# Performance work log

Hardware: AMD Instinct MI355X
Metric: run time of the kernel (lower is better)

The kernel has to match this reference:

```python
"""One layer of a hybrid autoregressive decoder trunk (post-norm, DeepNorm residual scaling).

Token-mixing sub-layer (Griffin-style parallel branches with learned gates):
  h = x @ W_in + b_in  (one combined projection whose columns are partitioned into
      stick-breaking q/k/v, forgetting-attention q/k/v, per-head forget-gate logits,
      and two D_MODEL-wide branch gates)
  branch A: causal stick-breaking attention (8 heads, no softmax, no positions)
  branch B: causal forgetting attention, FoX (8 heads, cumulative log-forget bias)
  each branch projected to D_MODEL, merged by per-channel sigmoid gates, then W_out
  x <- LayerNorm(alpha * x + mix)
Channel-mixing sub-layer (ConvGLU / MixFFN style):
  a = gelu(causal_dwconv3(x @ W_gate)) * (x @ W_val);  x <- LayerNorm(alpha * x + a @ W_down)

Inputs: x (BATCH, SEQ, D_MODEL) float32 plus per-layer weights with leading DEPTH axis.
Output: (BATCH, SEQ, D_MODEL).
"""
import jax, jax.numpy as jnp
from jax import lax
import numpy as np

D_MODEL = 1024
BATCH = 16
SEQ = 4096
DEPTH = 1

HEAD_DIM = 64
N_HEADS_SB = 8
N_HEADS_FOX = 8
D_SB = N_HEADS_SB * HEAD_DIM
D_FOX = N_HEADS_FOX * HEAD_DIM
D_FF = 2816
CONV_WIDTH = 3
Q_BLOCK = 128
LN_EPS = 1e-5
DEEPNORM_ALPHA = (2.0 * DEPTH) ** 0.25
DEEPNORM_BETA = (8.0 * DEPTH) ** -0.25
FORGET_BIAS_MEAN = 3.0

SPLIT_SIZES = (D_SB, D_SB, D_SB, D_FOX, D_FOX, D_FOX, N_HEADS_FOX, D_MODEL, D_MODEL)
SPLIT_POINTS = tuple(int(v) for v in np.cumsum(SPLIT_SIZES)[:-1])
N_IN = int(sum(SPLIT_SIZES))


def layer_norm(x, g, b):
    xf = x.astype(jnp.float32)
    mean = jnp.mean(xf, axis=-1, keepdims=True)
    var = jnp.mean(jnp.square(xf - mean), axis=-1, keepdims=True)
    y = (xf - mean) * lax.rsqrt(var + LN_EPS)
    return (y * g.astype(jnp.float32) + b.astype(jnp.float32)).astype(x.dtype)


def split_heads(t, n_heads):
    b, s, _ = t.shape
    return t.reshape(b, s, n_heads, HEAD_DIM).transpose(0, 2, 1, 3)


def merge_heads(t):
    b, h, s, d = t.shape
    return t.transpose(0, 2, 1, 3).reshape(b, s, h * d)


def stick_breaking_attention(q, k, v):
    """q, k, v: (B, H, S, dh). A[t,s] = beta_ts * prod_{s<j<t} (1 - beta_tj), s < t."""
    seq = q.shape[2]
    scale = HEAD_DIM ** -0.5
    outs = []
    for i in range(seq // Q_BLOCK):
        end = (i + 1) * Q_BLOCK
        qb = q[:, :, i * Q_BLOCK:end]
        kb, vb = k[:, :, :end], v[:, :, :end]
        z = jnp.einsum('bhqd,bhkd->bhqk', qb, kb).astype(jnp.float32) * scale
        q_pos = jnp.arange(i * Q_BLOCK, end)
        k_pos = jnp.arange(end)
        strict = k_pos[None, :] < q_pos[:, None]
        log_beta = jax.nn.log_sigmoid(z)
        log_one_minus = jnp.where(strict, jax.nn.log_sigmoid(-z), 0.0)
        suffix = lax.cumsum(log_one_minus, axis=3, reverse=True) - log_one_minus
        weights = jnp.where(strict, jnp.exp(log_beta + suffix), 0.0)
        outs.append(jnp.einsum('bhqk,bhkd->bhqd', weights.astype(vb.dtype), vb))
    return jnp.concatenate(outs, axis=2)


def forgetting_attention(q, k, v, cum_log_f):
    """q, k, v: (B, H, S, dh); cum_log_f: (B, H, S) float32 = sum_{j<=t} log f_j.
    logit[t,s] = q_t.k_s/sqrt(d) + cum_log_f[t] - cum_log_f[s], s <= t, softmax over s."""
    seq = q.shape[2]
    scale = HEAD_DIM ** -0.5
    outs = []
    for i in range(seq // Q_BLOCK):
        end = (i + 1) * Q_BLOCK
        qb = q[:, :, i * Q_BLOCK:end]
        kb, vb = k[:, :, :end], v[:, :, :end]
        c_q = cum_log_f[:, :, i * Q_BLOCK:end]
        c_k = cum_log_f[:, :, :end]
        z = jnp.einsum('bhqd,bhkd->bhqk', qb, kb).astype(jnp.float32) * scale
        z = z + c_q[..., :, None] - c_k[..., None, :]
        q_pos = jnp.arange(i * Q_BLOCK, end)
        k_pos = jnp.arange(end)
        causal = k_pos[None, :] <= q_pos[:, None]
        p = jax.nn.softmax(jnp.where(causal, z, -jnp.inf), axis=-1)
        outs.append(jnp.einsum('bhqk,bhkd->bhqd', p.astype(vb.dtype), vb))
    return jnp.concatenate(outs, axis=2)


def causal_depthwise_conv(u, w_conv, b_conv):
    """u: (B, S, F); w_conv: (CONV_WIDTH, F) with last tap = current position."""
    seq = u.shape[1]
    u_pad = jnp.pad(u, ((0, 0), (CONV_WIDTH - 1, 0), (0, 0)))
    y = b_conv
    for tap in range(CONV_WIDTH):
        y = y + w_conv[tap] * u_pad[:, tap:tap + seq]
    return y


def setup_inputs(seed: int = 0) -> dict:
    key = jax.random.key(seed)
    ks = jax.random.split(key, 16)
    f32 = jnp.float32
    x = jax.random.normal(ks[0], (BATCH, SEQ, D_MODEL), f32)
    col_scale = np.ones((N_IN,), np.float32)
    bounds = (0,) + SPLIT_POINTS + (N_IN,)
    for idx in (2, 5):
        col_scale[bounds[idx]:bounds[idx + 1]] = DEEPNORM_BETA
    bias_offset = np.zeros((N_IN,), np.float32)
    bias_offset[bounds[6]:bounds[7]] = FORGET_BIAS_MEAN
    w_in = jax.random.normal(ks[1], (DEPTH, D_MODEL, N_IN), f32) * D_MODEL ** -0.5 * jnp.asarray(col_scale)
    b_in = 0.02 * jax.random.normal(ks[2], (DEPTH, N_IN), f32) + jnp.asarray(bias_offset)
    w_proj_sb = jax.random.normal(ks[3], (DEPTH, D_SB, D_MODEL), f32) * D_SB ** -0.5 * DEEPNORM_BETA
    w_proj_fox = jax.random.normal(ks[4], (DEPTH, D_FOX, D_MODEL), f32) * D_FOX ** -0.5 * DEEPNORM_BETA
    w_out = jax.random.normal(ks[5], (DEPTH, D_MODEL, D_MODEL), f32) * D_MODEL ** -0.5 * DEEPNORM_BETA
    ln1_g = 1.0 + 0.02 * jax.random.normal(ks[6], (DEPTH, D_MODEL), f32)
    ln1_b = 0.02 * jax.random.normal(ks[7], (DEPTH, D_MODEL), f32)
    w_up = jax.random.normal(ks[8], (DEPTH, D_MODEL, 2 * D_FF), f32) * D_MODEL ** -0.5
    w_conv = jax.random.normal(ks[9], (DEPTH, CONV_WIDTH, D_FF), f32) * CONV_WIDTH ** -0.5
    b_conv = 0.02 * jax.random.normal(ks[10], (DEPTH, D_FF), f32)
    w_down = jax.random.normal(ks[11], (DEPTH, D_FF, D_MODEL), f32) * D_FF ** -0.5 * DEEPNORM_BETA
    ln2_g = 1.0 + 0.02 * jax.random.normal(ks[12], (DEPTH, D_MODEL), f32)
    ln2_b = 0.02 * jax.random.normal(ks[13], (DEPTH, D_MODEL), f32)
    return {'x': x, 'w_in': w_in, 'b_in': b_in, 'w_proj_sb': w_proj_sb,
            'w_proj_fox': w_proj_fox, 'w_out': w_out, 'ln1_g': ln1_g, 'ln1_b': ln1_b,
            'w_up': w_up, 'w_conv': w_conv, 'b_conv': b_conv, 'w_down': w_down,
            'ln2_g': ln2_g, 'ln2_b': ln2_b}


def reference(x, w_in, b_in, w_proj_sb, w_proj_fox, w_out, ln1_g, ln1_b,
              w_up, w_conv, b_conv, w_down, ln2_g, ln2_b):
    for l in range(DEPTH):
        h = jnp.einsum('bsd,dn->bsn', x, w_in[l]) + b_in[l]
        q_sb, k_sb, v_sb, q_fx, k_fx, v_fx, f_logit, g_sb, g_fx = jnp.split(h, SPLIT_POINTS, axis=-1)
        o_sb = stick_breaking_attention(split_heads(q_sb, N_HEADS_SB),
                                        split_heads(k_sb, N_HEADS_SB),
                                        split_heads(v_sb, N_HEADS_SB))
        cum_log_f = lax.cumsum(jax.nn.log_sigmoid(f_logit.astype(jnp.float32)), axis=1)
        o_fx = forgetting_attention(split_heads(q_fx, N_HEADS_FOX),
                                    split_heads(k_fx, N_HEADS_FOX),
                                    split_heads(v_fx, N_HEADS_FOX),
                                    cum_log_f.transpose(0, 2, 1))
        y_sb = jnp.einsum('bse,ed->bsd', merge_heads(o_sb), w_proj_sb[l])
        y_fx = jnp.einsum('bse,ed->bsd', merge_heads(o_fx), w_proj_fox[l])
        merged = jax.nn.sigmoid(g_sb) * y_sb + jax.nn.sigmoid(g_fx) * y_fx
        mix = jnp.einsum('bsd,de->bse', merged, w_out[l])
        x = layer_norm(DEEPNORM_ALPHA * x + mix, ln1_g[l], ln1_b[l])
        u = jnp.einsum('bsd,df->bsf', x, w_up[l])
        u_gate, u_val = jnp.split(u, 2, axis=-1)
        a = jax.nn.gelu(causal_depthwise_conv(u_gate, w_conv[l], b_conv[l]), approximate=False) * u_val
        ffn = jnp.einsum('bsf,fd->bsd', a, w_down[l])
        x = layer_norm(DEEPNORM_ALPHA * x + ffn, ln2_g[l], ln2_b[l])
    return x
```

## Files before the change

kernel.hip:

```cpp
#include <hip/hip_runtime.h>
#include <hip/hip_cooperative_groups.h>
#include <hip/hip_bf16.h>
#include <cstdio>
#include <cstdint>
#include <cmath>
namespace cg = cooperative_groups;
__device__ __forceinline__ int fresh_tid() { int t = threadIdx.x; asm volatile("" : "+v"(t)); return t; }

constexpr int BATCH = 16, SEQ = 4096, DMODEL = 1024, MTOK = BATCH * SEQ;
constexpr int NIN_SRC = 5128, NIN = 5120, FF = 2816;
constexpr float DN_ALPHA = 1.189207115002721f, LN_EPS = 1e-5f;
constexpr float QSCALE2 = 0.125f * 1.4426950408889634f;
constexpr float LOG2E = 1.4426950408889634f;

namespace pg8 {
#define PG8_LAS __attribute__((address_space(3)))
typedef unsigned short bf16_t;
typedef short bf16x8 __attribute__((ext_vector_type(8)));
typedef float f32x4 __attribute__((ext_vector_type(4)));
typedef unsigned u32x4 __attribute__((ext_vector_type(4)));
constexpr int BM = 256, BK = 64, HALF = 128, HTB = HALF * BK * 2  , STAGE_BYTES = 8 * HTB, NXCD = 8, WGM = 8;

__host__ __device__ __forceinline__ int lds_byte(int r, int c) { const int st = (r >> 4) * 2 + (c >> 5), rr = r & 15, cc = c & 31, ob = rr * 64 + cc * 2; return st * 1024 + (ob ^ (((ob >> 9) & 1) << 5)); }
__host__ __device__ __forceinline__ void stage_rc(int b, int& R, int& C) { const int st = b / 1024, sb = b % 1024, swz = sb ^ (((sb >> 9) & 1) << 5); R = (st >> 1) * 16 + swz / 64; C = (st & 1) * 32 + (swz % 64) / 2; }
// ... 289 lines not shown
#undef PG8_BAR
#undef PG8_SCHED
}
}
namespace attn_body {
using bf16=__hip_bfloat16;
using bf16x8=__attribute__((ext_vector_type(8)))short;
using s16x4=__attribute__((ext_vector_type(4)))short;
using f32x16=__attribute__((ext_vector_type(16)))float;
using f32x4=__attribute__((ext_vector_type(4)))float;
using u32x4=__attribute__((ext_vector_type(4)))unsigned;
constexpr int NHEAD=8,SEQ=4096,D=64,DM=5120,DMO=1024;
constexpr int NW=8,QBLK=32,QB=QBLK*NW,KVBLK=64,NQB=SEQ/QB;
__device__ __forceinline__ int crow(int r,int hi){return (r&3)+8*(r>>2)+4*hi;}
#define SBAR() __builtin_amdgcn_sched_barrier(0)
__device__ __forceinline__ void cmask(f32x16&p0,f32x16&p1,int jb,int qrel,int hi){
  const float NEG=-INFINITY; int kb=64*jb+4*hi;
  #pragma unroll
  for(int r=0;r<16;++r){int kv=kb+(r&3)+8*(r>>2); if(kv>qrel)p0[r]=NEG; if(kv+32>qrel)p1[r]=NEG;}
}
constexpr int NSLOT=3, SLOTB=8192;
constexpr int LDS_K=0, LDS_V=NSLOT*SLOTB, LDS_WS=2*NSLOT*SLOTB, LDS_OST=LDS_WS+NW*64*4, LDS_CB=LDS_OST+NW*4096, LDS_BYTES=LDS_CB+SEQ*4;
__device__ __forceinline__ void glds16(const void*gsrc,unsigned lds_dst){unsigned keep;
  asm volatile("s_mov_b32 %0, m0\n\ts_mov_b32 m0, %2\n\ts_nop 0\n\tglobal_load_lds_dwordx4 %1, off\n\ts_mov_b32 m0, %0":"=&s"(keep):"v"(gsrc),"s"(lds_dst):"memory");}
__device__ __forceinline__ float max3f(float a,float b,float c){float r;asm("v_max3_f32 %0, %1, %2, %3":"=v"(r):"v"(a),"v"(b),"v"(c));return r;}
__device__ __forceinline__ float max2f(float a,float b){float r;asm("v_max_f32_e32 %0, %1, %2":"=v"(r):"v"(a),"v"(b));return r;}
__device__ __forceinline__ float fadd_s(float a,float b){float r;asm("v_add_f32_e32 %0, %1, %2":"=v"(r):"v"(a),"v"(b));return r;}
__device__ __forceinline__ float fsub_s(float a,float b){float r;asm("v_sub_f32_e32 %0, %1, %2":"=v"(r):"v"(a),"v"(b));return r;}
typedef float f32x2_t __attribute__((ext_vector_type(2))); typedef __bf16 bf16x2_t __attribute__((ext_vector_type(2)));
__device__ __forceinline__ unsigned cvtpk_s(float lo,float hi){f32x2_t v={lo,hi};bf16x2_t b=__builtin_convertvector(v,bf16x2_t);return __builtin_bit_cast(unsigned,b);}
#define WAIT_BAR(N) asm volatile("s_waitcnt vmcnt(" #N ") lgkmcnt(0)\n\ts_barrier":::"memory")

__device__ __forceinline__ void qkt(f32x16&p0,f32x16&p1,const char*Kslot,const bf16x8*qr,int r32,int hi){
  const char*kb=Kslot+hi*1024+r32*16;
  #pragma unroll
  for(int d0=0;d0<4;++d0){
    const bf16x8 b0=*reinterpret_cast<const bf16x8*>(kb+d0*2048);
    const bf16x8 b1=*reinterpret_cast<const bf16x8*>(kb+d0*2048+512);
    p0=__builtin_amdgcn_mfma_f32_32x32x16_bf16(b0,qr[d0],p0,0,0,0);p1=__builtin_amdgcn_mfma_f32_32x32x16_bf16(b1,qr[d0],p1,0,0,0);}
}
typedef __attribute__((address_space(3))) const char* lds_cptr;
typedef short v4i16_t __attribute__((ext_vector_type(4)));
__device__ __forceinline__ void kload8(bf16x8*kf,lds_cptr kp){
  kf[0]=*(const __attribute__((address_space(3))) bf16x8*)(kp);      kf[1]=*(const __attribute__((address_space(3))) bf16x8*)(kp+512);
  kf[2]=*(const __attribute__((address_space(3))) bf16x8*)(kp+2048); kf[3]=*(const __attribute__((address_space(3))) bf16x8*)(kp+2560);
  kf[4]=*(const __attribute__((address_space(3))) bf16x8*)(kp+4096); kf[5]=*(const __attribute__((address_space(3))) bf16x8*)(kp+4608);
  kf[6]=*(const __attribute__((address_space(3))) bf16x8*)(kp+6144); kf[7]=*(const __attribute__((address_space(3))) bf16x8*)(kp+6656);
}
__device__ __forceinline__ void kload2(bf16x8*kf,lds_cptr kp,int j){ kf[2*j]=*(const __attribute__((address_space(3))) bf16x8*)(kp+j*2048); kf[2*j+1]=*(const __attribute__((address_space(3))) bf16x8*)(kp+j*2048+512); }
__device__ __forceinline__ s16x4 vtr(lds_cptr p){ return __builtin_bit_cast(s16x4,__builtin_amdgcn_ds_read_tr16_b64_v4i16((__attribute__((address_space(3))) v4i16_t*)p)); }
__device__ __forceinline__ float rowmax(const f32x16&p0,const f32x16&p1){
  float a=max3f(p0[0],p0[1],p1[0]),b=max3f(p0[2],p0[3],p1[1]);a=max3f(a,p1[2],p1[3]);
  #pragma unroll
  for(int r=4;r<16;r+=4){a=max3f(a,p0[r],p0[r+1]);b=max3f(b,p0[r+2],p0[r+3]);a=max3f(a,p1[r],p1[r+1]);b=max3f(b,p1[r+2],p1[r+3]);}
  const float m=max2f(a,b);
  auto rr=__builtin_amdgcn_permlane32_swap(__float_as_uint(m),__float_as_uint(m),false,false);
  return max2f(__uint_as_float(rr[0]),__uint_as_float(rr[1]));
}
__device__ __forceinline__ void pv(f32x16*o,int vb,bf16x8 pa0,bf16x8 pa1,bf16x8 pa2,bf16x8 pa3){
  #pragma unroll
  for(int d0=0;d0<2;++d0){s16x4 lo[4],hi[4];
    #pragma unroll
    for(int ks=0;ks<4;++ks){
      asm volatile("ds_read_b64_tr_b16 %0,%1 offset:%c2":"=&v"(lo[ks]):"v"(vb),"i"(d0*4096+ks*1024):"memory");
      asm volatile("ds_read_b64_tr_b16 %0,%1 offset:%c2":"=&v"(hi[ks]):"v"(vb),"i"(d0*4096+ks*1024+512):"memory");}
    asm volatile("s_waitcnt lgkmcnt(0)":::"memory");SBAR();
    #define PK(k) (bf16x8){lo[k][0],lo[k][1],lo[k][2],lo[k][3],hi[k][0],hi[k][1],hi[k][2],hi[k][3]}
    o[d0]=__builtin_amdgcn_mfma_f32_32x32x16_bf16(pa0,PK(0),o[d0],0,0,0);
    o[d0]=__builtin_amdgcn_mfma_f32_32x32x16_bf16(pa1,PK(1),o[d0],0,0,0);
    o[d0]=__builtin_amdgcn_mfma_f32_32x32x16_bf16(pa2,PK(2),o[d0],0,0,0);
    o[d0]=__builtin_amdgcn_mfma_f32_32x32x16_bf16(pa3,PK(3),o[d0],0,0,0);
    #undef PK
  }
}
typedef __attribute__((address_space(3))) const f32x4* lds_f4ptr;
#define CBADD(P0,P1,t) do{ const lds_f4ptr cp_=(lds_f4ptr)(cbl+(t)*256); \
    _Pragma("unroll") for(int g_=0;g_<4;++g_){ const f32x4 a_=cp_[2*g_], b_=cp_[8+2*g_]; \
      P0[4*g_]+=a_[0]-mhat;P0[4*g_+1]+=a_[1]-mhat;P0[4*g_+2]+=a_[2]-mhat;P0[4*g_+3]+=a_[3]-mhat; \
      P1[4*g_]+=b_[0]-mhat;P1[4*g_+1]+=b_[1]-mhat;P1[4*g_+2]+=b_[2]-mhat;P1[4*g_+3]+=b_[3]-mhat; } }while(0)

#ifndef ATTN_STORE16
#define ATTN_STORE16(p,v) (*(u32x4*)(p)=(v))
#endif
template<int THRL> __device__ __forceinline__ void attn_unit(int b,int h,int qb,const bf16*Q,const bf16*__restrict__ K,const bf16*__restrict__ V,bf16*O,const float*__restrict__ cbg,char*shm){
  const int tid=fresh_tid(),lane=tid&63,r32=lane&31,hi=lane>>5; const int wid=__builtin_amdgcn_readfirstlane(tid>>6);
  const long rowbase=(long)b*SEQ; const int q0=qb*QB;
  const bf16*Qw=Q+(rowbase+q0+wid*QBLK)*DM+h*D;
  const bf16*Kh=K+rowbase*DM+h*D,*Vh=V+rowbase*DM+h*D;
  const unsigned lds0=(unsigned)(uintptr_t)shm;
  float*wsf=(float*)(shm+LDS_WS)+wid*64;
  { const f32x4*src=(const f32x4*)cbg; f32x4*dst=(f32x4*)(shm+LDS_CB); const int n4=(q0+QB)/4; for(int i=tid;i<n4;i+=NW*64)dst[i]=src[i]; }
  asm volatile("s_waitcnt vmcnt(0)":::"memory");
  const bf16*ksrc=Kh+(long)lane*DM+wid*8;
  const bf16*vsrc=Vh+(long)(16*(wid&3)+(lane>>2))*DM+(wid>>2)*32+(lane&3)*8;
  const unsigned kdst=lds0+LDS_K+wid*1024, vdst=lds0+LDS_V+wid*1024;
  #define DMA_K(t,slot) glds16(ksrc+(long)(t)*KVBLK*DM,(unsigned)__builtin_amdgcn_readfirstlane(kdst+(slot)))
  #define DMA_V(t,slot) glds16(vsrc+(long)(t)*KVBLK*DM,(unsigned)__builtin_amdgcn_readfirstlane(vdst+(slot)))
  const int vb0=(int)(lds0+LDS_V)+((lane>>4)&1)*32+(lane&3)*8+(4*hi+((lane&15)>>2))*64;
  const char*Kbase=shm+LDS_K; bf16x8 kf[8];
  const lds_cptr shm3=(lds_cptr)shm; const lds_cptr kp0=shm3+LDS_K+hi*1024+r32*16; const lds_cptr vp0=shm3+LDS_V+((lane>>4)&1)*32+(lane&3)*8+(4*hi+((lane&15)>>2))*64;
  const lds_cptr cbl=shm3+LDS_CB+hi*16;
  const int NT=(q0+QB)/KVBLK;
  DMA_K(0,0);DMA_V(0,0);DMA_K(1,SLOTB);
  bf16x8 qr[4];
  #pragma unroll
  for(int d0=0;d0<4;++d0)qr[d0]=*reinterpret_cast<const bf16x8*>(&Qw[(long)r32*DM+d0*16+hi*8]);
  float mhat=0.f,l_reg=0.f;f32x16 o[2];o[0]=f32x16{};o[1]=f32x16{};
  const int qrel=wid*QBLK+r32;
  #define CMASK(P0,P1,t) do{int jb_=(t)-(NT-4); if(jb_>=0)cmask(P0,P1,jb_,qrel,hi);}while(0)
  bool resc=false;
  #define START(P0,P1) do{ const float rm=rowmax(P0,P1); resc=false; \
    { const float dl=rm; mhat=fadd_s(mhat,dl); \
      _Pragma("unroll") for(int r=0;r<16;++r){P0[r]=fsub_s(P0[r],dl);P1[r]=fsub_s(P1[r],dl);} } \
    _Pragma("unroll") for(int r=0;r<16;++r)P0[r]=__builtin_amdgcn_exp2f(P0[r]); }while(0)
  #define RESC() do{ if(resc){ asm volatile("s_waitcnt lgkmcnt(0)":::"memory"); \
      _Pragma("unroll") for(int d_=0;d_<2;++d_) _Pragma("unroll") for(int r=0;r<16;++r)o[d_][r]*=wsf[crow(r,hi)]; } }while(0)
  f32x16 pA0,pA1,pB0,pB1;
  int sl_prev=0,sl_cur=0,sl_next=SLOTB;
  #define ROT() do{sl_prev=sl_cur;sl_cur=sl_next;sl_next=(sl_next==(NSLOT-1)*SLOTB)?0:sl_next+SLOTB;}while(0)
  DMA_K(2,2*SLOTB);
  WAIT_BAR(3);
  pA0=f32x16{};pA1=f32x16{};
  qkt(pA0,pA1,Kbase,qr,r32,hi);asm volatile("s_nop 15\n\ts_nop 7":"+v"(pA0),"+v"(pA1));CBADD(pA0,pA1,0);CMASK(pA0,pA1,0);
  START(pA0,pA1);
  _Pragma("unroll") for(int r=0;r<16;++r)pA1[r]=__builtin_amdgcn_exp2f(pA1[r]);
  WAIT_BAR(0);
  DMA_K(3,0);DMA_V(1,SLOTB);
  ROT();
  kload8(kf,kp0+sl_cur);
  WAIT_BAR(2);
  s16x4 vlo[8],vhi[8]; u32x4 pw0,pw1,pw2,pw3;
  #define PKW(P,B) cvtpk_s(P[B],P[B+1])
  #define PAF(k) __builtin_bit_cast(bf16x8,pw##k)
  #define VFR(i) (bf16x8){vlo[i][0],vlo[i][1],vlo[i][2],vlo[i][3],vhi[i][0],vhi[i][1],vhi[i][2],vhi[i][3]}
  #define PIN(x) asm volatile("":"+v"(x))
  #define MX3(a,b,c) __builtin_fmaxf(__builtin_fmaxf((a),(b)),(c))
  #define GAPA(MF,A0,A1,A2,A3,W0,W1,PW) do{ MF; sacc+=A0; sacc+=A1; sacc+=A2; sacc+=A3; PIN(sacc); W0; W1; PIN(PW); SBAR(); }while(0)
  #define EX(v) __builtin_amdgcn_exp2f(v)
  #define GAPB(MF,X,B) do{ MF; X[B]=EX(X[B]); X[B+1]=EX(X[B+1]); X[B+2]=EX(X[B+2]); X[B+3]=EX(X[B+3]); PIN(X); SBAR(); }while(0)
  #define VRD(i) do{ vlo[i]=vtr(vp_+(((i)>>2)*4096+((i)&3)*1024)); vhi[i]=vtr(vp_+(((i)>>2)*4096+((i)&3)*1024+512)); }while(0)
  #define KRD(G,j) do{ if(G){ kload2(kf,kp0+sl_next,j); SBAR(); } }while(0)
  #define STEP(C0,C1,P0,P1,t,GK,GV,GL) do{ SBAR(); \
    const lds_cptr vp_=vp0+sl_prev; \
    float sacc=(P0[0]+P0[1]); \
    GAPA(C0=__builtin_amdgcn_mfma_f32_32x32x16_bf16(kf[0],qr[0],f32x16{},0,0,0), P0[2],P0[3],P0[4],P0[5],     pw0[0]=PKW(P0,0), pw0[1]=PKW(P0,2), pw0); \
    GAPA(C1=__builtin_amdgcn_mfma_f32_32x32x16_bf16(kf[1],qr[0],f32x16{},0,0,0), P0[6],P0[7],P0[8],P0[9],     pw0[2]=PKW(P0,4), pw0[3]=PKW(P0,6), pw0); \
    GAPA(C0=__builtin_amdgcn_mfma_f32_32x32x16_bf16(kf[2],qr[1],C0,0,0,0),   P0[10],P0[11],P0[12],P0[13], pw1[0]=PKW(P0,8), pw1[1]=PKW(P0,10), pw1); \
    GAPA(C1=__builtin_amdgcn_mfma_f32_32x32x16_bf16(kf[3],qr[1],C1,0,0,0),   P0[14],P0[15],P1[0],P1[1],   pw1[2]=PKW(P0,12),pw1[3]=PKW(P0,14), pw1); \
    GAPA(C0=__builtin_amdgcn_mfma_f32_32x32x16_bf16(kf[4],qr[2],C0,0,0,0),   P1[2],P1[3],P1[4],P1[5],     pw2[0]=PKW(P1,0), pw2[1]=PKW(P1,2), pw2); \
    GAPA(C1=__builtin_amdgcn_mfma_f32_32x32x16_bf16(kf[5],qr[2],C1,0,0,0),   P1[6],P1[7],P1[8],P1[9],     pw2[2]=PKW(P1,4), pw2[3]=PKW(P1,6), pw2); \
    GAPA(C0=__builtin_amdgcn_mfma_f32_32x32x16_bf16(kf[6],qr[3],C0,0,0,0),   P1[10],P1[11],P1[12],P1[13], pw3[0]=PKW(P1,8), pw3[1]=PKW(P1,10), pw3); \
    GAPA(C1=__builtin_amdgcn_mfma_f32_32x32x16_bf16(kf[7],qr[3],C1,0,0,0),   P1[14],P1[15],0.f,0.f,       pw3[2]=PKW(P1,12),pw3[3]=PKW(P1,14), pw3); \
    l_reg+=sacc; \
    if(GK){DMA_K((t)+3,sl_cur);} if(GV){DMA_V((t)+1,sl_next);} \
    CBADD(C0,C1,t); CMASK(C0,C1,t); \
    { float a=MX3(C0[0],C0[1],C1[0]),b=MX3(C0[2],C0[3],C1[1]); a=MX3(a,C1[2],C1[3]); \
      _Pragma("unroll") for(int r=4;r<16;r+=4){a=MX3(a,C0[r],C0[r+1]);b=MX3(b,C0[r+2],C0[r+3]);a=MX3(a,C1[r],C1[r+1]);b=MX3(b,C1[r+2],C1[r+3]);} \
      float rm=__builtin_fmaxf(a,b); { auto rr=__builtin_amdgcn_permlane32_swap(__float_as_uint(rm),__float_as_uint(rm),false,false); rm=__builtin_fmaxf(__uint_as_float(rr[0]),__uint_as_float(rr[1])); } \
      resc=false; \
      if(__builtin_expect(__any(rm>(float)THRL),0)){ const float dl=__builtin_fmaxf(rm,0.f); mhat+=dl; \
        _Pragma("unroll") for(int r=0;r<16;++r){C0[r]-=dl;C1[r]-=dl;} \
        const float f=__builtin_amdgcn_exp2f(-dl); l_reg*=f; if(hi==0)wsf[r32]=f; resc=true; } } \
    SBAR(); VRD(0); VRD(4); VRD(1); SBAR(); \
    GAPB(o[0]=__builtin_amdgcn_mfma_f32_32x32x16_bf16(PAF(0),VFR(0),o[0],0,0,0), C0,0); VRD(5); SBAR(); \
    GAPB(o[1]=__builtin_amdgcn_mfma_f32_32x32x16_bf16(PAF(0),VFR(4),o[1],0,0,0), C0,4); VRD(2); SBAR(); \
    KRD(GL,0); GAPB(o[0]=__builtin_amdgcn_mfma_f32_32x32x16_bf16(PAF(1),VFR(1),o[0],0,0,0), C0,8); VRD(6); SBAR(); \
    KRD(GL,1); GAPB(o[1]=__builtin_amdgcn_mfma_f32_32x32x16_bf16(PAF(1),VFR(5),o[1],0,0,0), C0,12); VRD(3); SBAR(); \
    KRD(GL,2); GAPB(o[0]=__builtin_amdgcn_mfma_f32_32x32x16_bf16(PAF(2),VFR(2),o[0],0,0,0), C1,0); VRD(7); SBAR(); \
    KRD(GL,3); GAPB(o[1]=__builtin_amdgcn_mfma_f32_32x32x16_bf16(PAF(2),VFR(6),o[1],0,0,0), C1,4); \
    GAPB(o[0]=__builtin_amdgcn_mfma_f32_32x32x16_bf16(PAF(3),VFR(3),o[0],0,0,0), C1,8); \
    GAPB(o[1]=__builtin_amdgcn_mfma_f32_32x32x16_bf16(PAF(3),VFR(7),o[1],0,0,0), C1,12); \
    }while(0)
  int t=1;
  #undef CMASK
  #define CMASK(P0,P1,t) do{}while(0)
  for(;t+5<NT;t+=2){
    STEP(pB0,pB1,pA0,pA1,t,true,true,true);     WAIT_BAR(2); RESC(); ROT();
    STEP(pA0,pA1,pB0,pB1,t+1,true,true,true);   WAIT_BAR(2); RESC(); ROT();
  }
  #undef CMASK
  #define CMASK(P0,P1,t) do{int jb_=(t)-(NT-4); if(jb_>=0)cmask(P0,P1,jb_,qrel,hi);}while(0)
  #define ENDW(tt) do{ if((tt)+3<NT){WAIT_BAR(2);} else if((tt)+2<NT){WAIT_BAR(1);} else {WAIT_BAR(0);} }while(0)
  for(;t+1<NT;t+=2){
    STEP(pB0,pB1,pA0,pA1,t,(t+3<NT),(t+1<NT),(t+1<NT));       ENDW(t);   RESC(); ROT();
    STEP(pA0,pA1,pB0,pB1,t+1,(t+4<NT),(t+2<NT),(t+2<NT));     ENDW(t+1); RESC(); ROT();
// ... 31 lines not shown
  asm volatile("s_waitcnt lgkmcnt(0)\n\ts_barrier":::"memory");
  #undef DMA_K
  #undef DMA_V
  #undef CMASK
  #undef START
  #undef RESC
  #undef ROT
}

constexpr float SB_THR=40.f;
__device__ __forceinline__ void sb_unit(int b,int h,int qb,const bf16*Q,const bf16*__restrict__ K,const bf16*__restrict__ V,bf16*O,char*shm){
  const int tid=fresh_tid(),lane=tid&63,r32=lane&31,hi=lane>>5; const int wid=__builtin_amdgcn_readfirstlane(tid>>6);
  const long rowbase=(long)b*SEQ; const int q0=qb*QB;
  const bf16*Qw=Q+(rowbase+q0+wid*QBLK)*DM+h*D;
  const bf16*Kh=K+rowbase*DM+h*D,*Vh=V+rowbase*DM+h*D;
  const unsigned lds0=(unsigned)(uintptr_t)shm;
  volatile __attribute__((address_space(3))) unsigned*flags=(volatile __attribute__((address_space(3))) unsigned*)((lds_cptr)shm+LDS_WS);
  const bf16*ksrc=Kh+(long)lane*DM+wid*8;
  const bf16*vsrc=Vh+(long)(16*(wid&3)+(lane>>2))*DM+(wid>>2)*32+(lane&3)*8;
  const unsigned kdst=lds0+LDS_K+wid*1024, vdst=lds0+LDS_V+wid*1024;
  #define DMA_K(t,slot) glds16(ksrc+(long)(t)*KVBLK*DM,(unsigned)__builtin_amdgcn_readfirstlane(kdst+(slot)))
  #define DMA_V(t,slot) glds16(vsrc+(long)(t)*KVBLK*DM,(unsigned)__builtin_amdgcn_readfirstlane(vdst+(slot)))
  const int vb0=(int)(lds0+LDS_V)+((lane>>4)&1)*32+(lane&3)*8+(4*hi+((lane&15)>>2))*64;
  const int NT=(q0+QB)/KVBLK;
  DMA_K(NT-1,0);DMA_V(NT-1,0);
  bf16x8 qr[4];
  #pragma unroll
  for(int d0=0;d0<4;++d0)qr[d0]=*reinterpret_cast<const bf16x8*>(&Qw[(long)r32*DM+d0*16+hi*8]);
  f32x16 o[2];o[0]=f32x16{};o[1]=f32x16{};
  float carry=0.f;
  const int qabs=q0+wid*QBLK+r32;
  for(int it=0;it<NT;++it){
    const int t=NT-1-it; const int s=(it&1)*SLOTB;
    WAIT_BAR(0);
    if(it>0){ const volatile __attribute__((address_space(3))) unsigned*fl=flags+((it-1)&1)*8; const unsigned a=fl[0]&fl[1]&fl[2]&fl[3]&fl[4]&fl[5]&fl[6]&fl[7]; if(__builtin_amdgcn_readfirstlane(a)!=0u)break; }
    if(t>0){ DMA_K(t-1,s^SLOTB); DMA_V(t-1,s^SLOTB); }
    f32x16 p0=f32x16{},p1=f32x16{};
    qkt(p0,p1,shm+LDS_K+s,qr,r32,hi);
    const int kvb=64*t+4*hi;
    float lomv[32],gs[8],pgs[8];
    #pragma unroll
    for(int G=0;G<8;++G){ float sum=0.f;
      #pragma unroll
      for(int i=0;i<4;++i){ const int idx=4*G+i, r=idx&15; const float z=(idx<16)?p0[r]:p1[r];
        const float sp=__builtin_amdgcn_logf(1.f+__builtin_amdgcn_exp2f(-__builtin_fabsf(z)));
        const bool valid=(kvb+8*G+i)<qabs;
        const float lb=__builtin_fminf(z,0.f)-sp; const float lom=valid?(-__builtin_fmaxf(z,0.f)-sp):0.f;
        sum+=lom; lomv[idx]=lom; if(idx<16)p0[r]=lb; else p1[r]=lb; }
      gs[G]=sum; }
    #pragma unroll
    for(int G=0;G<8;++G)pgs[G]=__shfl_xor(gs[G],32);
    float run=carry;
    #pragma unroll
    for(int G=7;G>=0;--G){ const float off=run+((hi==0)?pgs[G]:0.f);
      float e[4]; e[3]=off; e[2]=e[3]+lomv[4*G+3]; e[1]=e[2]+lomv[4*G+2]; e[0]=e[1]+lomv[4*G+1];
      #pragma unroll
      for(int i=0;i<4;++i){ const int idx=4*G+i, r=idx&15; const bool valid=(kvb+8*G+i)<qabs; const float lb=(idx<16)?p0[r]:p1[r];
        const float w=valid?__builtin_amdgcn_exp2f(lb+e[i]):0.f; if(idx<16)p0[r]=w; else p1[r]=w; }
      run+=gs[G]+pgs[G]; }
    carry=run;
    u32x4 pw0,pw1,pw2,pw3;
    pw0=(u32x4){cvtpk_s(p0[0],p0[1]),cvtpk_s(p0[2],p0[3]),cvtpk_s(p0[4],p0[5]),cvtpk_s(p0[6],p0[7])};
    pw1=(u32x4){cvtpk_s(p0[8],p0[9]),cvtpk_s(p0[10],p0[11]),cvtpk_s(p0[12],p0[13]),cvtpk_s(p0[14],p0[15])};
    pw2=(u32x4){cvtpk_s(p1[0],p1[1]),cvtpk_s(p1[2],p1[3]),cvtpk_s(p1[4],p1[5]),cvtpk_s(p1[6],p1[7])};
    pw3=(u32x4){cvtpk_s(p1[8],p1[9]),cvtpk_s(p1[10],p1[11]),cvtpk_s(p1[12],p1[13]),cvtpk_s(p1[14],p1[15])};
    SBAR();
    pv(o,vb0+s,__builtin_bit_cast(bf16x8,pw0),__builtin_bit_cast(bf16x8,pw1),__builtin_bit_cast(bf16x8,pw2),__builtin_bit_cast(bf16x8,pw3));
    const bool alldone=__all(carry<-SB_THR)!=0;
    if(lane==0)flags[(it&1)*8+wid]=alldone?1u:0u;
  }
  bf16*Ow=O+(rowbase+q0+wid*QBLK)*DMO+h*D;
  { bf16*stg=(bf16*)(shm+LDS_OST)+wid*2048;
    #pragma unroll
    for(int r=0;r<16;++r){const int orow=crow(r,hi);
      #pragma unroll
      for(int d0=0;d0<2;++d0)stg[orow*64+d0*32+r32]=__float2bfloat16(o[d0][r]);}
    asm volatile("s_waitcnt lgkmcnt(0)":::"memory");
    #pragma unroll
    for(int i=0;i<4;++i){const int row=i*8+(lane>>3),ch=lane&7; const u32x4 v=*(const u32x4*)(stg+row*64+ch*8); ATTN_STORE16(Ow+(long)row*DMO+ch*8,v);} }
  asm volatile("s_waitcnt lgkmcnt(0)\n\ts_barrier":::"memory");
  #undef DMA_K
  #undef DMA_V
}
#undef SBAR
#undef WAIT_BAR
#undef CBADD
}
constexpr int NWAVES = 8;
constexpr size_t MiB = 1u << 20;
constexpr size_t WS_WIN = 2 * MiB, WS_WP = 12 * MiB, WS_WOUT = 14 * MiB, WS_WUP = 16 * MiB, WS_WDN = 27 * MiB;
constexpr size_t WS_FL = 34 * MiB, WS_CB = 36 * MiB;
constexpr size_t WS_R1 = 40 * MiB;
constexpr size_t WS_R2 = 168 * MiB;
constexpr size_t WS_R3 = 296 * MiB;
constexpr size_t WS_A2 = WS_R3 + 352 * MiB, WS_END = 1000 * MiB;
constexpr int RING_BYTES = 131072, MISC_OFF = RING_BYTES, LDS_BYTES = 147456;
static_assert(attn_body::LDS_BYTES <= RING_BYTES, "attention scratch fits the ring");

#define LAS __attribute__((address_space(3)))
typedef unsigned short bf16raw;
typedef unsigned v4u __attribute__((ext_vector_type(4)));
typedef float f32x4 __attribute__((ext_vector_type(4)));
#define LDS_WAIT() asm volatile("s_waitcnt lgkmcnt(0)" ::: "memory")
__device__ __forceinline__ unsigned f2bf(float f) { unsigned u = __builtin_bit_cast(unsigned, f); return (u + 0x7fffu + ((u >> 16) & 1u)) >> 16; }
__device__ __forceinline__ unsigned pk2(float lo, float hi) { return f2bf(lo) | (f2bf(hi) << 16); }
__device__ __forceinline__ float wave_sum(float v) {
#pragma unroll
    for (int o = 1; o < 64; o <<= 1) v += __shfl_xor(v, o);
    return v;
}
__device__ __forceinline__ void transpose_item(const float* W, int Nsrc, int src_col, bf16raw* WT, int ldk, int kdst0, int n0, int k0, LAS float* scr, int lane) {
#pragma unroll 8
    for (int i = 0; i < 32; ++i) { const int kk = 2 * i + (lane >> 5); scr[kk * 33 + (lane & 31)] = W[(size_t)(k0 + kk) * Nsrc + src_col + (lane & 31)]; }
    LDS_WAIT(); asm volatile("" ::: "memory");
    const int c = lane & 7;
#pragma unroll
    for (int j = 0; j < 4; ++j) { const int n = (lane >> 3) + 8 * j; const LAS float* s = scr + (8 * c) * 33 + n;
        v4u o; o.x = pk2(s[0 * 33], s[1 * 33]); o.y = pk2(s[2 * 33], s[3 * 33]); o.z = pk2(s[4 * 33], s[5 * 33]); o.w = pk2(s[6 * 33], s[7 * 33]);
        *(v4u*)(WT + (size_t)(n0 + n) * ldk + kdst0 + k0 + 8 * c) = o; }
    LDS_WAIT(); asm volatile("" ::: "memory");
}
__device__ __forceinline__ void ln_rows(const float* src, float* dstf, bf16raw* dstb, const float* g, const float* bb, int gw, int NGW, int lane) {
    f32x4 gv[4], bv[4];
#pragma unroll
    for (int j = 0; j < 4; ++j) { gv[j] = ((const f32x4*)g)[lane + 64 * j]; bv[j] = ((const f32x4*)bb)[lane + 64 * j]; }
    for (int m = gw; m < MTOK; m += NGW) {
        const f32x4* xr = (const f32x4*)(src + (size_t)m * DMODEL) + lane;
        f32x4 v[4]; float s = 0.f;
#pragma unroll
        for (int j = 0; j < 4; ++j) { v[j] = xr[64 * j]; s += (v[j].x + v[j].y) + (v[j].z + v[j].w); }
        const float mean = wave_sum(s) * (1.f / DMODEL); float s2 = 0.f;
#pragma unroll
        for (int j = 0; j < 4; ++j) { v[j] = v[j] - mean; s2 += (v[j].x * v[j].x + v[j].y * v[j].y) + (v[j].z * v[j].z + v[j].w * v[j].w); }
        const float rstd = 1.f / sqrtf(wave_sum(s2) * (1.f / DMODEL) + LN_EPS);
        f32x4* of = (f32x4*)(dstf + (size_t)m * DMODEL) + lane;
#pragma unroll
        for (int j = 0; j < 4; ++j) { v[j] = v[j] * rstd * gv[j] + bv[j]; of[64 * j] = v[j]; }
        if (dstb) { unsigned long long* o8 = (unsigned long long*)(dstb + (size_t)m * DMODEL) + lane;
#pragma unroll
            for (int j = 0; j < 4; ++j) o8[64 * j] = (unsigned long long)pk2(v[j].x, v[j].y) | ((unsigned long long)pk2(v[j].z, v[j].w) << 32); }
    }
}

struct Args { const float* in[14]; float* out; unsigned char* ws; };
__global__ void __launch_bounds__(NWAVES * 64, 2) hybrid_fwd(Args args) {
    extern __shared__ __attribute__((aligned(16))) unsigned char lds[];
    cg::grid_group grid = cg::this_grid();
    LAS unsigned char* L = (LAS unsigned char*)lds;
    const int wave = __builtin_amdgcn_readfirstlane((int)threadIdx.x >> 6);
    const int G = gridDim.x, bx = blockIdx.x; const int vcu = (G % 8 == 0) ? (bx % 8) * (G / 8) + bx / 8 : bx;
    const int gw = vcu * NWAVES + wave, NGW = G * NWAVES;
    unsigned char* ws = args.ws;
    const float* x = args.in[0]; const float* w_in = args.in[1]; const float* b_in = args.in[2]; const float* w_psb = args.in[3]; const float* w_pfx = args.in[4];
    const float* w_out = args.in[5]; const float* ln1_g = args.in[6]; const float* ln1_b = args.in[7]; const float* w_up = args.in[8]; const float* w_conv = args.in[9];
    const float* b_conv = args.in[10]; const float* w_down = args.in[11]; const float* ln2_g = args.in[12]; const float* ln2_b = args.in[13];
    float* out = args.out;
    bf16raw* Win_t = (bf16raw*)(ws + WS_WIN); bf16raw* Wp_t = (bf16raw*)(ws + WS_WP); bf16raw* Wout_t = (bf16raw*)(ws + WS_WOUT); bf16raw* Wup_t = (bf16raw*)(ws + WS_WUP); bf16raw* Wdn_t = (bf16raw*)(ws + WS_WDN);
    float* FL = (float*)(ws + WS_FL); float* CB = (float*)(ws + WS_CB);
    bf16raw* R1 = (bf16raw*)(ws + WS_R1); bf16raw* R2 = (bf16raw*)(ws + WS_R2); bf16raw* HB = (bf16raw*)(ws + WS_R3); bf16raw* UG = (bf16raw*)(ws + WS_R3); bf16raw* A2 = (bf16raw*)(ws + WS_A2);

    {
        const int tid = fresh_tid(), lane = tid & 63;
        LAS float* scr = (LAS float*)(L + wave * 16384);
        constexpr int I_IN = 16 * 160, I_PS = 8 * 32, I_PF = 8 * 32, I_O = 16 * 32, I_UP = 16 * 176, I_DN = 44 * 32;
        constexpr int NITEMS = I_IN + I_PS + I_PF + I_O + I_UP + I_DN;
        for (int it = gw; it < NITEMS; it += NGW) {
            int r = it;
            if (r < I_IN) { const int kb = r / 160, nb = r % 160, n0 = 32 * nb; transpose_item(w_in, NIN_SRC, n0 + (n0 >= 3072 ? 8 : 0), Win_t, 1024, 0, n0, 64 * kb, scr, lane); continue; } r -= I_IN;
            if (r < I_PS) { const int kb = r / 32, nb = r % 32; transpose_item(w_psb, 1024, 32 * nb, Wp_t, 1024, 0, 32 * nb, 64 * kb, scr, lane); continue; } r -= I_PS;
            if (r < I_PF) { const int kb = r / 32, nb = r % 32; transpose_item(w_pfx, 1024, 32 * nb, Wp_t, 1024, 512, 32 * nb, 64 * kb, scr, lane); continue; } r -= I_PF;
            if (r < I_O) { const int kb = r / 32, nb = r % 32; transpose_item(w_out, 1024, 32 * nb, Wout_t, 1024, 0, 32 * nb, 64 * kb, scr, lane); continue; } r -= I_O;
            if (r < I_UP) { const int kb = r / 176, nb = r % 176; transpose_item(w_up, 2 * FF, 32 * nb, Wup_t, 1024, 0, 32 * nb, 64 * kb, scr, lane); continue; } r -= I_UP;
            { const int kb = r / 32, nb = r % 32; transpose_item(w_down, 1024, 32 * nb, Wdn_t, FF, 0, 32 * nb, 64 * kb, scr, lane); }
        }
        __syncthreads();
        LAS float* WF = (LAS float*)L;
        for (int idx = tid; idx < 8192; idx += NWAVES * 64) { const int k = idx >> 3, jj = idx & 7; const int lk = (k & 255) >> 2, j = k >> 8, e = k & 3;
            WF[((j * 4 + e) * 64 + lk) * 8 + jj] = w_in[(size_t)k * NIN_SRC + 3072 + jj]; }
        __syncthreads();
        float bf[8];
#pragma unroll
        for (int jj = 0; jj < 8; ++jj) bf[jj] = b_in[3072 + jj];
        for (int m = gw; m < MTOK; m += NGW) {
            const f32x4* xr = (const f32x4*)(x + (size_t)m * DMODEL) + lane;
            f32x4 v[4];
#pragma unroll
            for (int j = 0; j < 4; ++j) v[j] = xr[64 * j];
            unsigned long long* o8 = (unsigned long long*)(R1 + (size_t)m * DMODEL) + lane;
#pragma unroll
            for (int j = 0; j < 4; ++j) o8[64 * j] = (unsigned long long)pk2(v[j].x, v[j].y) | ((unsigned long long)pk2(v[j].z, v[j].w) << 32);
            float a8[8];
#pragma unroll
            for (int jj = 0; jj < 8; ++jj) a8[jj] = 0.f;
#pragma unroll
            for (int j = 0; j < 4; ++j)
#pragma unroll
                for (int e = 0; e < 4; ++e) { const LAS f32x4* wp = (const LAS f32x4*)(WF + ((j * 4 + e) * 64 + lane) * 8); const f32x4 w0 = wp[0], w1 = wp[1]; const float xv = v[j][e];
                    a8[0] += xv * w0[0]; a8[1] += xv * w0[1]; a8[2] += xv * w0[2]; a8[3] += xv * w0[3]; a8[4] += xv * w1[0]; a8[5] += xv * w1[1]; a8[6] += xv * w1[2]; a8[7] += xv * w1[3]; }
#pragma unroll
            for (int jj = 0; jj < 8; ++jj) a8[jj] = wave_sum(a8[jj]) + bf[jj];
            if (lane == 0) { f32x4* fo = (f32x4*)(FL + (size_t)m * 8); fo[0] = (f32x4){a8[0], a8[1], a8[2], a8[3]}; fo[1] = (f32x4){a8[4], a8[5], a8[6], a8[7]}; }
        }
        __syncthreads();
    }
    grid.sync();

    for (int bh = bx; bh < BATCH * 8; bh += G) {
        const int tid = fresh_tid(), lane = tid & 63;
        LAS float* wt = (LAS float*)(L + MISC_OFF);
        const int b = bh >> 3, h = bh & 7;
        float v[8]; float run = 0.f;
#pragma unroll
        for (int i = 0; i < 8; ++i) { const float f = FL[((size_t)b * SEQ + 8 * tid + i) * 8 + h]; run += fminf(f, 0.f) - log1pf(expf(-fabsf(f))); v[i] = run; }
        float xs = run;
#pragma unroll
        for (int o = 1; o < 64; o <<= 1) { const float y = __shfl_up(xs, o); if (lane >= o) xs += y; }
        if (lane == 63) wt[wave] = xs;
        __syncthreads();
        float pre = xs - run;
        for (int w = 0; w < wave; ++w) pre += wt[w];
#pragma unroll
        for (int i = 0; i < 8; ++i) CB[(size_t)bh * SEQ + 8 * tid + i] = -(pre + v[i]) * LOG2E;
        __syncthreads();
    }
    {
        pg8::Gemm g{R1, Win_t, MTOK, NIN, 1024}; pg8::StaticOrder S; S.init(MTOK, NIN, G, bx);
        pg8::EpiInProj E{HB, b_in};
#ifndef SKIP_G1
        pg8::gemm_phase<pg8::EpiInProj, pg8::StaticOrder, true, true>(L, g, S, E);

#endif
    }
    grid.sync();

    for (int vs = vcu; vs < 256; vs += G) {
        const int bh = vs >> 1, sub = vs & 1, b = bh >> 3, h = bh & 7;
        const attn_body::bf16* H = (const attn_body::bf16*)HB; attn_body::bf16* OB = (attn_body::bf16*)R1;
        for (int i = 0; i < 8; ++i) { const int j = i >> 1; const int qb = (i & 1) ? 15 - 2 * j - sub : 2 * j + sub;
#ifndef SKIP_SB
            attn_body::sb_unit(b, h, qb, H, H + 512, H + 1024, OB, (char*)lds);
#endif
        }
        for (int i = 0; i < 8; ++i) { const int j = i >> 1; const int qb = (i & 1) ? 15 - 2 * j - sub : 2 * j + sub;
#ifndef SKIP_FOX
            attn_body::attn_unit<16>(b, h, qb, H + 1536, H + 2048, H + 2560, OB + 512, CB + (size_t)bh * SEQ, (char*)lds);
#endif
        }
    }
    grid.sync();

    {
        pg8::Gemm g{R1, Wp_t, MTOK, DMODEL, 1024}; pg8::StaticOrder S; S.init(MTOK, DMODEL, G, bx);
        pg8::EpiMerged E{R2, HB};
#ifndef SKIP_G2
        pg8::gemm_phase<pg8::EpiMerged, pg8::StaticOrder, true, true>(L, g, S, E);

#endif
    }
    grid.sync();
    {
        pg8::Gemm g{R2, Wout_t, MTOK, DMODEL, 1024}; pg8::StaticOrder S; S.init(MTOK, DMODEL, G, bx);
        pg8::EpiResF32 E{x, out};
#ifndef SKIP_G3
        pg8::gemm_phase<pg8::EpiResF32, pg8::StaticOrder, true, true>(L, g, S, E);

#endif
    }
    grid.sync();
#ifndef SKIP_LN
    ln_rows(out, out, R1, ln1_g, ln1_b, gw, NGW, fresh_tid() & 63);
#endif
    grid.sync();
    {
        pg8::Gemm g{R1, Wup_t, MTOK, FF, 1024}; pg8::StaticOrder S; S.init(MTOK, FF, G, bx);
        pg8::EpiPlainBf16 E{UG, FF};
#ifndef SKIP_G4
        pg8::gemm_phase<pg8::EpiPlainBf16, pg8::StaticOrder, true, true>(L, g, S, E);

#endif
    }
    grid.sync();
    {
        pg8::Gemm g{R1, Wup_t + (size_t)FF * 1024, MTOK, FF, 1024}; pg8::StaticOrder S; S.init(MTOK, FF, G, bx);
        pg8::EpiConvGlu E{UG, A2, w_conv, b_conv};
#ifndef SKIP_G5
        pg8::gemm_phase<pg8::EpiConvGlu, pg8::StaticOrder, true, true>(L, g, S, E);

#endif
    }
    grid.sync();
    {
        pg8::Gemm g{A2, Wdn_t, MTOK, DMODEL, FF}; pg8::StaticOrder S; S.init(MTOK, DMODEL, G, bx);
        pg8::EpiResF32 E{out, out};
#ifndef SKIP_G6
        pg8::gemm_phase<pg8::EpiResF32, pg8::StaticOrder, true, true>(L, g, S, E);

#endif
    }
    grid.sync();
#ifndef SKIP_LN
    ln_rows(out, out, nullptr, ln2_g, ln2_b, gw, NGW, fresh_tid() & 63);
#endif
}

extern "C" void kernel_launch(void* const* d_in, const int* in_sizes, int n_in, void* d_out, int out_size, void* d_ws, size_t ws_size, hipStream_t stream) {
    static int grid_blocks = 0;
    if (grid_blocks == 0) {
        if (n_in != 14 || out_size != MTOK * DMODEL || ws_size < WS_END) { fprintf(stderr, "kernel_launch: unexpected problem (n_in %d, out %d, ws %zu)\n", n_in, out_size, ws_size); grid_blocks = -1; return; }
        int dev = 0, cus = 0, per_cu = 0;
        (void)hipGetDevice(&dev); (void)hipDeviceGetAttribute(&cus, hipDeviceAttributeMultiprocessorCount, dev);
        if (hipFuncSetAttribute((const void*)hybrid_fwd, hipFuncAttributeMaxDynamicSharedMemorySize, LDS_BYTES) != hipSuccess) fprintf(stderr, "kernel_launch: hipFuncSetAttribute failed\n");
        if (hipOccupancyMaxActiveBlocksPerMultiprocessor(&per_cu, (const void*)hybrid_fwd, NWAVES * 64, LDS_BYTES) != hipSuccess || per_cu < 1) { fprintf(stderr, "kernel_launch: occupancy query says %d\n", per_cu); per_cu = 1; }
        (void)hipGetLastError();
        grid_blocks = cus * per_cu;
    }
    if (grid_blocks < 0) return;
    Args a{};
    for (int i = 0; i < 14; ++i) a.in[i] = (const float*)d_in[i];
    a.out = (float*)d_out; a.ws = (unsigned char*)d_ws;
    void* kargs[] = {&a};
    hipError_t e = hipLaunchCooperativeKernel((const void*)hybrid_fwd, dim3(grid_blocks), dim3(NWAVES * 64), kargs, LDS_BYTES, stream);
    if (e != hipSuccess) fprintf(stderr, "cooperative launch failed: %s (grid %d)\n", hipGetErrorString(e), grid_blocks);
}
```

Baseline: 3.339 ms.

## Per-wave stick-breaking tasks and bound-based KV block skipping in forgetting attention

Replaces the workgroup-level stick-breaking unit with independent per-wave tasks that walk KV blocks backward and exit early once the accumulated log-stick falls below a threshold, removing workgroup barriers. For forgetting attention, it computes per-64-row max norms of Q and K plus the cumulative forget bias. It then uses a Cauchy-Schwarz bound to skip leading KV blocks whose contribution is provably negligible (more than about 40 in log2 units below the diagonal bound). This saves work when forget gates decay strongly, at the cost of a norm prepass and a potential tiny accuracy loss from dropping small terms.

```diff
diff --git a/kernel.hip b/kernel.hip
--- a/kernel.hip
+++ b/kernel.hip
@@ -395,14 +395,15 @@
 #ifndef ATTN_STORE16
 #define ATTN_STORE16(p,v) (*(u32x4*)(p)=(v))
 #endif
-template<int THRL> __device__ __forceinline__ void attn_unit(int b,int h,int qb,const bf16*Q,const bf16*__restrict__ K,const bf16*__restrict__ V,bf16*O,const float*__restrict__ cbg,char*shm){
+template<int THRL> __device__ __forceinline__ void attn_unit(int b,int h,int qb,int T0,const bf16*Q,const bf16*__restrict__ K,const bf16*__restrict__ V,bf16*O,const float*__restrict__ cbg,char*shm){
   const int tid=fresh_tid(),lane=tid&63,r32=lane&31,hi=lane>>5; const int wid=__builtin_amdgcn_readfirstlane(tid>>6);
   const long rowbase=(long)b*SEQ; const int q0=qb*QB;
   const bf16*Qw=Q+(rowbase+q0+wid*QBLK)*DM+h*D;
-  const bf16*Kh=K+rowbase*DM+h*D,*Vh=V+rowbase*DM+h*D;
+  const bf16*Kh=K+(rowbase+(long)T0*KVBLK)*DM+h*D,*Vh=V+(rowbase+(long)T0*KVBLK)*DM+h*D;
+  cbg+=T0*KVBLK;
   const unsigned lds0=(unsigned)(uintptr_t)shm;
   float*wsf=(float*)(shm+LDS_WS)+wid*64;
-  { const f32x4*src=(const f32x4*)cbg; f32x4*dst=(f32x4*)(shm+LDS_CB); const int n4=(q0+QB)/4; for(int i=tid;i<n4;i+=NW*64)dst[i]=src[i]; }
+  { const f32x4*src=(const f32x4*)cbg; f32x4*dst=(f32x4*)(shm+LDS_CB); const int n4=(q0+QB-T0*KVBLK)/4; for(int i=tid;i<n4;i+=NW*64)dst[i]=src[i]; }
   asm volatile("s_waitcnt vmcnt(0)":::"memory");
   const bf16*ksrc=Kh+(long)lane*DM+wid*8;
   const bf16*vsrc=Vh+(long)(16*(wid&3)+(lane>>2))*DM+(wid>>2)*32+(lane&3)*8;
@@ -413,7 +414,7 @@
   const char*Kbase=shm+LDS_K; bf16x8 kf[8];
   const lds_cptr shm3=(lds_cptr)shm; const lds_cptr kp0=shm3+LDS_K+hi*1024+r32*16; const lds_cptr vp0=shm3+LDS_V+((lane>>4)&1)*32+(lane&3)*8+(4*hi+((lane&15)>>2))*64;
   const lds_cptr cbl=shm3+LDS_CB+hi*16;
-  const int NT=(q0+QB)/KVBLK;
+  const int NT=(q0+QB)/KVBLK-T0;
   DMA_K(0,0);DMA_V(0,0);DMA_K(1,SLOTB);
   bf16x8 qr[4];
   #pragma unroll
@@ -611,6 +612,74 @@
   #undef DMA_K
   #undef DMA_V
 }
+__device__ __forceinline__ void sb_wave_task(int b,int h,int blk,const bf16*Q,const bf16*__restrict__ K,const bf16*__restrict__ V,bf16*O,char*shm){
+  const int tid=fresh_tid(),lane=tid&63,r32=lane&31,hi=lane>>5; const int wid=__builtin_amdgcn_readfirstlane(tid>>6);
+  const long rowbase=(long)b*SEQ; const int q0=blk*QBLK;
+  const bf16*Qw=Q+(rowbase+q0)*DM+h*D;
+  const bf16*Kh=K+rowbase*DM+h*D,*Vh=V+rowbase*DM+h*D;
+  char*slot=shm+wid*16384;
+  const unsigned lds0=(unsigned)(uintptr_t)slot;
+  const bf16*ksrc=Kh+(long)lane*DM;
+  const bf16*vsrc=Vh+(long)(lane>>2)*DM+(lane&3)*8;
+  const int vb0=(int)(lds0+8192)+((lane>>4)&1)*32+(lane&3)*8+(4*hi+((lane&15)>>2))*64;
+  bf16x8 qr[4];
+  #pragma unroll
+  for(int d0=0;d0<4;++d0)qr[d0]=*reinterpret_cast<const bf16x8*>(&Qw[(long)r32*DM+d0*16+hi*8]);
+  f32x16 o[2];o[0]=f32x16{};o[1]=f32x16{};
+  float carry=0.f;
+  const int qabs=q0+r32;
+  for(int t=q0/KVBLK;t>=0;--t){
+    asm volatile("s_waitcnt lgkmcnt(0)":::"memory");
+    #pragma unroll
+    for(int c=0;c<8;++c)glds16(ksrc+(long)t*KVBLK*DM+c*8,(unsigned)__builtin_amdgcn_readfirstlane(lds0+c*1024));
+    #pragma unroll
+    for(int j=0;j<8;++j)glds16(vsrc+((long)t*KVBLK+16*(j&3))*DM+(j>>2)*32,(unsigned)__builtin_amdgcn_readfirstlane(lds0+8192+j*1024));
+    asm volatile("s_waitcnt vmcnt(0)":::"memory");
+    f32x16 p0=f32x16{},p1=f32x16{};
+    qkt(p0,p1,slot,qr,r32,hi);
+    const int kvb=64*t+4*hi;
+    float lomv[32],gs[8],pgs[8];
+    #pragma unroll
+    for(int G=0;G<8;++G){ float sum=0.f;
+      #pragma unroll
+      for(int i=0;i<4;++i){ const int idx=4*G+i, r=idx&15; const float z=(idx<16)?p0[r]:p1[r];
+        const float sp=__builtin_amdgcn_logf(1.f+__builtin_amdgcn_exp2f(-__builtin_fabsf(z)));
+        const bool valid=(kvb+8*G+i)<qabs;
+        const float lb=__builtin_fminf(z,0.f)-sp; const float lom=valid?(-__builtin_fmaxf(z,0.f)-sp):0.f;
+        sum+=lom; lomv[idx]=lom; if(idx<16)p0[r]=lb; else p1[r]=lb; }
+      gs[G]=sum; }
+    #pragma unroll
+    for(int G=0;G<8;++G)pgs[G]=__shfl_xor(gs[G],32);
+    float run=carry;
+    #pragma unroll
+    for(int G=7;G>=0;--G){ const float off=run+((hi==0)?pgs[G]:0.f);
+      float e[4]; e[3]=off; e[2]=e[3]+lomv[4*G+3]; e[1]=e[2]+lomv[4*G+2]; e[0]=e[1]+lomv[4*G+1];
+      #pragma unroll
+      for(int i=0;i<4;++i){ const int idx=4*G+i, r=idx&15; const bool valid=(kvb+8*G+i)<qabs; const float lb=(idx<16)?p0[r]:p1[r];
+        const float w=valid?__builtin_amdgcn_exp2f(lb+e[i]):0.f; if(idx<16)p0[r]=w; else p1[r]=w; }
+      run+=gs[G]+pgs[G]; }
+    carry=run;
+    u32x4 pw0,pw1,pw2,pw3;
+    pw0=(u32x4){cvtpk_s(p0[0],p0[1]),cvtpk_s(p0[2],p0[3]),cvtpk_s(p0[4],p0[5]),cvtpk_s(p0[6],p0[7])};
+    pw1=(u32x4){cvtpk_s(p0[8],p0[9]),cvtpk_s(p0[10],p0[11]),cvtpk_s(p0[12],p0[13]),cvtpk_s(p0[14],p0[15])};
+    pw2=(u32x4){cvtpk_s(p1[0],p1[1]),cvtpk_s(p1[2],p1[3]),cvtpk_s(p1[4],p1[5]),cvtpk_s(p1[6],p1[7])};
+    pw3=(u32x4){cvtpk_s(p1[8],p1[9]),cvtpk_s(p1[10],p1[11]),cvtpk_s(p1[12],p1[13]),cvtpk_s(p1[14],p1[15])};
+    SBAR();
+    pv(o,vb0,__builtin_bit_cast(bf16x8,pw0),__builtin_bit_cast(bf16x8,pw1),__builtin_bit_cast(bf16x8,pw2),__builtin_bit_cast(bf16x8,pw3));
+    if(__all(carry<-SB_THR))break;
+  }
+  asm volatile("s_waitcnt lgkmcnt(0)":::"memory");
+  bf16*Ow=O+(rowbase+q0)*DMO+h*D;
+  { bf16*stg=(bf16*)slot;
+    #pragma unroll
+    for(int r=0;r<16;++r){const int orow=crow(r,hi);
+      #pragma unroll
+      for(int d0=0;d0<2;++d0)stg[orow*64+d0*32+r32]=__float2bfloat16(o[d0][r]);}
+    asm volatile("s_waitcnt lgkmcnt(0)":::"memory");
+    #pragma unroll
+    for(int i=0;i<4;++i){const int row=i*8+(lane>>3),ch=lane&7; const u32x4 v=*(const u32x4*)(stg+row*64+ch*8); ATTN_STORE16(Ow+(long)row*DMO+ch*8,v);} }
+  asm volatile("s_waitcnt lgkmcnt(0)":::"memory");
+}
 #undef SBAR
 #undef WAIT_BAR
 #undef CBADD
@@ -765,14 +834,33 @@
     for (int vs = vcu; vs < 256; vs += G) {
         const int bh = vs >> 1, sub = vs & 1, b = bh >> 3, h = bh & 7;
         const attn_body::bf16* H = (const attn_body::bf16*)HB; attn_body::bf16* OB = (attn_body::bf16*)R1;
-        for (int i = 0; i < 8; ++i) { const int j = i >> 1; const int qb = (i & 1) ? 15 - 2 * j - sub : 2 * j + sub;
-#ifndef SKIP_SB
-            attn_body::sb_unit(b, h, qb, H, H + 512, H + 1024, OB, (char*)lds);
-#endif
+        for (int i = 0; i < 8; ++i) attn_body::sb_wave_task(b, h, sub * 64 + wave * 8 + i, H, H + 512, H + 1024, OB, (char*)lds);
+        __syncthreads();
+        LAS float* tabK = (LAS float*)(L + MISC_OFF + 1024); LAS float* tabQ = tabK + 64; LAS float* tabC = tabQ + 64;
+        {
+            const int tid = fresh_tid(), lane = tid & 63;
+            for (int jt = 0; jt < 8; ++jt) { const int row = tid + 512 * jt;
+                const v4u* kp = (const v4u*)(HB + ((size_t)b * SEQ + row) * NIN + 2048 + h * 64); const v4u* qp = (const v4u*)(HB + ((size_t)b * SEQ + row) * NIN + 1536 + h * 64);
+                float ks = 0.f, qs = 0.f;
+#pragma unroll
+                for (int c = 0; c < 8; ++c) { const v4u kv = kp[c], qv = qp[c];
+#pragma unroll
+                    for (int e = 0; e < 4; ++e) { const float a0 = pg8::bf_lo(kv[e]), a1 = pg8::bf_hi(kv[e]), b0 = pg8::bf_lo(qv[e]), b1 = pg8::bf_hi(qv[e]); ks += a0 * a0 + a1 * a1; qs += b0 * b0 + b1 * b1; } }
+#pragma unroll
+                for (int o = 1; o < 64; o <<= 1) { ks = fmaxf(ks, __shfl_xor(ks, o)); qs = fmaxf(qs, __shfl_xor(qs, o)); }
+                if (lane == 0) { const int T = wave + 8 * jt; tabK[T] = sqrtf(ks) * 1.001f; tabQ[T] = sqrtf(qs) * 1.001f; tabC[T] = CB[(size_t)bh * SEQ + 64 * T + 63]; } }
+            __syncthreads();
         }
         for (int i = 0; i < 8; ++i) { const int j = i >> 1; const int qb = (i & 1) ? 15 - 2 * j - sub : 2 * j + sub;
+            int T0;
+            { const int lane = fresh_tid() & 63;
+              const float Qmax = fmaxf(fmaxf(tabQ[4 * qb], tabQ[4 * qb + 1]), fmaxf(tabQ[4 * qb + 2], tabQ[4 * qb + 3])), Kblk = fmaxf(fmaxf(tabK[4 * qb], tabK[4 * qb + 1]), fmaxf(tabK[4 * qb + 2], tabK[4 * qb + 3]));
+              const float LBm = CB[(size_t)bh * SEQ + 256 * qb] - Qmax * Kblk - 40.f;
+              const bool skip = (lane < 4 * qb) && (Qmax * tabK[lane] + tabC[lane] < LBm);
+              const unsigned long long mk = __ballot(skip);
+              int n = (~mk == 0ull) ? 64 : __builtin_ctzll(~mk); if (n > 4 * qb) n = 4 * qb; T0 = __builtin_amdgcn_readfirstlane(n & ~1); }
 #ifndef SKIP_FOX
-            attn_body::attn_unit<16>(b, h, qb, H + 1536, H + 2048, H + 2560, OB + 512, CB + (size_t)bh * SEQ, (char*)lds);
+            attn_body::attn_unit<16>(b, h, qb, T0, H + 1536, H + 2048, H + 2560, OB + 512, CB + (size_t)bh * SEQ, (char*)lds);
 #endif
         }
     }
```

Measured after the change: 3.197 ms. -4.2%, faster.
